# Performance work log

Hardware: AMD Instinct MI355X
Metric: run time of the kernel (lower is better)

## Reference

```python
import jax, jax.numpy as jnp
from jax import lax

D_MODEL = 1024
BATCH = 8
SEQ = 2048
DEPTH = 1
DEC_BATCH = 128
DEC_SEQ = 4
PAST_LEN = 16384

RWKV_HEAD = 64
D_RWKV = D_MODEL // 2
N_RWKV_HEADS = D_RWKV // RWKV_HEAD
DECAY_LORA = 64
AAA_LORA = 64
GATE_LORA = 128
D_SHIFT = 3 * D_RWKV + DECAY_LORA + AAA_LORA + GATE_LORA
D_POOL = D_MODEL - D_RWKV
POOL_WINDOWS = (2, 4, 8, 16)
N_POOL_GROUPS = len(POOL_WINDOWS)
POOL_GROUP = D_POOL // N_POOL_GROUPS
POOL_BUF = max(POOL_WINDOWS) - 1
D_IN = D_SHIFT + D_POOL
N_KEYS = 128
N_EXPERTS = N_KEYS * N_KEYS
PEER_HEADS = 8
PEER_TOPK = 16
PEER_DK = 256
PEER_DK_HALF = PEER_DK // 2
PEER_BLOCK = 128
PLE_DIM = 256
NORM_EPS = 1e-6
LNX_EPS = 64e-5


def rmsnorm(x, g):
    xf = x.astype(jnp.float32)
    y = xf * lax.rsqrt(jnp.mean(xf * xf, axis=-1, keepdims=True) + NORM_EPS)
    return (y * g.astype(jnp.float32)).astype(x.dtype)


def wkv_scan(s0, r, w, k, v, kk, a):
    def step(s, inp):
        r_t, w_t, k_t, v_t, kk_t, a_t = inp
        s_kk = jnp.einsum('bhij,bhj->bhi', s, -kk_t)
        s = (s * w_t[:, :, None, :]
             + s_kk[..., None] * (kk_t * a_t)[:, :, None, :]
             + v_t[..., None] * k_t[:, :, None, :])
        return s, jnp.einsum('bhij,bhj->bhi', s, r_t)
    xs = tuple(jnp.moveaxis(t.astype(jnp.float32), 1, 0) for t in (r, w, k, v, kk, a))
    s_final, out = lax.scan(step, s0.astype(jnp.float32), xs)
    return jnp.moveaxis(out, 0, 1), s_final


def rwkv7_mix(z, shift_prev, s0, mu, decay_w0, decay_b, a_0, a_b, g_b, k_k, k_a, r_k, lnx_g, lnx_b):
    B, T, _ = z.shape
    z_prev = jnp.concatenate([shift_prev[:, None, :].astype(z.dtype), z[:, :-1]], axis=1)
    zs = z + (z_prev - z) * mu
    r = zs[..., :D_RWKV]
    k = zs[..., D_RWKV:2 * D_RWKV]
    v = zs[..., 2 * D_RWKV:3 * D_RWKV]
    o = 3 * D_RWKV
    zw = zs[..., o:o + DECAY_LORA]
    za = zs[..., o + DECAY_LORA:o + DECAY_LORA + AAA_LORA]
    zg = zs[..., o + DECAY_LORA + AAA_LORA:]
    w_log = -jax.nn.softplus(-(decay_w0 + jnp.tanh(zw) @ decay_b).astype(jnp.float32)) - 0.5
    decay = jnp.exp(-jnp.exp(w_log))
    a = jax.nn.sigmoid(a_0 + za @ a_b)
    g = jax.nn.sigmoid(zg) @ g_b

    def heads(t):
        return t.reshape(B, T, N_RWKV_HEADS, RWKV_HEAD)

    r, k, v, a, decay = heads(r), heads(k), heads(v), heads(a), heads(decay)
    kkf = (k * k_k.reshape(N_RWKV_HEADS, RWKV_HEAD)).astype(jnp.float32)
    kk = kkf / jnp.maximum(jnp.sqrt(jnp.sum(kkf * kkf, axis=-1, keepdims=True)), 1e-12)
    k = k * (1 + (a - 1) * k_a.reshape(N_RWKV_HEADS, RWKV_HEAD))
    out, s_final = wkv_scan(s0, r, decay, k, v, kk, a)
    mean = jnp.mean(out, axis=-1, keepdims=True)
    var = jnp.mean(jnp.square(out - mean), axis=-1, keepdims=True)
    out = ((out - mean) * lax.rsqrt(var + LNX_EPS)).reshape(B, T, D_RWKV)
    out = out * lnx_g.astype(jnp.float32) + lnx_b.astype(jnp.float32)
    bonus = jnp.sum((r * k * r_k).astype(jnp.float32), axis=-1, keepdims=True) * v.astype(jnp.float32)
    y = (out + bonus.reshape(B, T, D_RWKV)) * g.astype(jnp.float32)
    return y.astype(z.dtype), z[:, -1], s_final


def pool_mix(u, buf, start_pos, pool_w, pool_scale):
    B, T, _ = u.shape
    ext = jnp.concatenate([buf.astype(u.dtype), u], axis=1)
    c = jnp.cumsum(ext.astype(jnp.float32), axis=1)
    c = jnp.concatenate([jnp.zeros((B, 1, D_POOL), jnp.float32), c], axis=1)
    pos = start_pos + jnp.arange(T, dtype=jnp.int32)
    lo = POOL_BUF + 1
    diffs = []
    for gi, wdw in enumerate(POOL_WINDOWS):
        sl = slice(gi * POOL_GROUP, (gi + 1) * POOL_GROUP)
        s = c[:, lo:lo + T, sl] - c[:, lo - wdw:lo - wdw + T, sl]
        cnt = jnp.minimum(pos + 1, wdw).astype(jnp.float32)
        diffs.append(s / cnt[None, :, None] - u[:, :, sl].astype(jnp.float32))
    pooled = jnp.stack(diffs, axis=2)
    y = jnp.einsum('btgc,gcd->btgd', pooled, pool_w.astype(jnp.float32)).reshape(B, T, D_POOL)
    y = y * pool_scale.astype(jnp.float32)
    return y.astype(u.dtype), ext[:, -POOL_BUF:]


def peer_ffn(xn, wq, sub_keys, u_tab, v_tab):
    B, T, D = xn.shape
    flat = xn.reshape(-1, D)
    n = flat.shape[0]
    pad = (-n) % PEER_BLOCK
    blocks = jnp.pad(flat, ((0, pad), (0, 0))).reshape(-1, PEER_BLOCK, D)

    def block_fn(xb):
        q = (xb @ wq).reshape(PEER_BLOCK, PEER_HEADS, 2, PEER_DK_HALF)
        s1 = jnp.einsum('thc,nc->thn', q[:, :, 0], sub_keys[0])
        s2 = jnp.einsum('thc,nc->thn', q[:, :, 1], sub_keys[1])
        v1, i1 = lax.top_k(s1, PEER_TOPK)
        v2, i2 = lax.top_k(s2, PEER_TOPK)
        cand = (v1[..., :, None] + v2[..., None, :]).reshape(PEER_BLOCK, PEER_HEADS, PEER_TOPK * PEER_TOPK)
        sc, ci = lax.top_k(cand, PEER_TOPK)
        e1 = jnp.take_along_axis(i1, ci // PEER_TOPK, axis=-1)
        e2 = jnp.take_along_axis(i2, ci % PEER_TOPK, axis=-1)
        expert = e1 * N_KEYS + e2
        gate = jax.nn.softmax(sc.astype(jnp.float32), axis=-1)
        ue = jnp.take(u_tab, expert, axis=0)
        act = jax.nn.gelu(jnp.einsum('thkd,td->thk', ue, xb).astype(jnp.float32), approximate=False) * gate
        ve = jnp.take(v_tab, expert, axis=0)
        return jnp.einsum('thk,thkd->td', act.astype(xb.dtype), ve)

    out = lax.map(block_fn, blocks).reshape(-1, D)[:n]
    return out.reshape(B, T, D)


def hybrid_layer(x, p, start_pos, shift_prev, wkv_prev, pool_prev, lw):
    n1 = rmsnorm(x, lw['norm_mix_g'])
    z = n1 @ lw['w_in']
    y_r, shift_new, wkv_new = rwkv7_mix(
        z[..., :D_SHIFT], shift_prev, wkv_prev, lw['shift_mu'], lw['decay_w0'], lw['decay_b'],
        lw['a_0'], lw['a_b'], lw['g_b'], lw['k_k'], lw['k_a'], lw['r_k'], lw['lnx_g'], lw['lnx_b'])
    y_p, pool_new = pool_mix(z[..., D_SHIFT:], pool_prev, start_pos, lw['pool_w'], lw['pool_scale'])
    h = x + jnp.concatenate([y_r, y_p], axis=-1) @ lw['w_out']
    h = h + peer_ffn(rmsnorm(h, lw['norm_ffn_g']), lw['peer_wq'], lw['peer_keys'], lw['peer_u'], lw['peer_v'])
    gate = jax.nn.sigmoid((rmsnorm(h, lw['norm_ple_g']) @ lw['ple_gate_w']).astype(jnp.float32))
    h = h + ((p @ lw['ple_w']).astype(jnp.float32) * gate).astype(h.dtype)
    return h, shift_new, wkv_new, pool_new


def setup_inputs(seed: int = 0) -> dict:
    key = jax.random.key(seed)
    ks = list(jax.random.split(key, 40))

    def nrm(shape, scale):
        return scale * jax.random.normal(ks.pop(), shape, jnp.float32)

    def unif(shape, lo, hi):
        return jax.random.uniform(ks.pop(), shape, jnp.float32, lo, hi)

    L = DEPTH
    return {
        'x_prompt': nrm((BATCH, SEQ, D_MODEL), 1.0),
        'x_sample': nrm((DEC_BATCH, DEC_SEQ, D_MODEL), 1.0),
        'state_shift': nrm((L, DEC_BATCH, D_SHIFT), 1.0),
        'state_wkv': nrm((L, DEC_BATCH, N_RWKV_HEADS, RWKV_HEAD, RWKV_HEAD), 0.3),
        'state_pool': nrm((L, DEC_BATCH, POOL_BUF, D_POOL), 1.0),
        'p_prompt': nrm((L, BATCH, SEQ, PLE_DIM), 1.0),
        'p_sample': nrm((L, DEC_BATCH, DEC_SEQ, PLE_DIM), 1.0),
        'norm_mix_g': 1.0 + nrm((L, D_MODEL), 0.02),
        'w_in': nrm((L, D_MODEL, D_IN), D_MODEL ** -0.5),
        'shift_mu': unif((L, D_SHIFT), 0.0, 1.0),
        'decay_w0': unif((L, D_RWKV), -4.0, 0.0),
        'decay_b': nrm((L, DECAY_LORA, D_RWKV), 0.1 * DECAY_LORA ** -0.5),
        'a_0': nrm((L, D_RWKV), 0.1),
        'a_b': nrm((L, AAA_LORA, D_RWKV), 0.5 * AAA_LORA ** -0.5),
        'g_b': nrm((L, GATE_LORA, D_RWKV), GATE_LORA ** -0.5),
        'k_k': 0.85 + nrm((L, D_RWKV), 0.05),
        'k_a': 1.0 + nrm((L, D_RWKV), 0.05),
        'r_k': nrm((L, N_RWKV_HEADS, RWKV_HEAD), 0.1),
        'lnx_g': 1.0 + nrm((L, D_RWKV), 0.02),
        'lnx_b': nrm((L, D_RWKV), 0.01),
        'pool_w': nrm((L, N_POOL_GROUPS, POOL_GROUP, POOL_GROUP), POOL_GROUP ** -0.5),
        'pool_scale': 1.0 + nrm((L, D_POOL), 0.02),
        'w_out': nrm((L, D_MODEL, D_MODEL), 0.5 * D_MODEL ** -0.5),
        'norm_ffn_g': 1.0 + nrm((L, D_MODEL), 0.02),
        'peer_wq': nrm((L, D_MODEL, PEER_HEADS * PEER_DK), D_MODEL ** -0.5),
        'peer_keys': nrm((L, 2, N_KEYS, PEER_DK_HALF), PEER_DK_HALF ** -0.5),
        'peer_u': nrm((L, N_EXPERTS, D_MODEL), D_MODEL ** -0.5),
        'peer_v': nrm((L, N_EXPERTS, D_MODEL), 0.2),
        'norm_ple_g': 1.0 + nrm((L, D_MODEL), 0.02),
        'ple_w': nrm((L, PLE_DIM, D_MODEL), PLE_DIM ** -0.5),
        'ple_gate_w': nrm((L, D_MODEL, D_MODEL), D_MODEL ** -0.5),
        'final_norm_g': 1.0 + nrm((D_MODEL,), 0.02),
    }


def reference(x_prompt, x_sample, state_shift, state_wkv, state_pool, p_prompt, p_sample,
              norm_mix_g, w_in, shift_mu, decay_w0, decay_b, a_0, a_b, g_b, k_k, k_a, r_k,
              lnx_g, lnx_b, pool_w, pool_scale, w_out, norm_ffn_g, peer_wq, peer_keys,
              peer_u, peer_v, norm_ple_g, ple_w, ple_gate_w, final_norm_g):
    hp, hs = x_prompt, x_sample
    sh_p, wk_p, po_p, sh_s, wk_s, po_s = [], [], [], [], [], []
    for i in range(DEPTH):
        lw = dict(norm_mix_g=norm_mix_g[i], w_in=w_in[i], shift_mu=shift_mu[i], decay_w0=decay_w0[i],
                  decay_b=decay_b[i], a_0=a_0[i], a_b=a_b[i], g_b=g_b[i], k_k=k_k[i], k_a=k_a[i],
                  r_k=r_k[i], lnx_g=lnx_g[i], lnx_b=lnx_b[i], pool_w=pool_w[i], pool_scale=pool_scale[i],
                  w_out=w_out[i], norm_ffn_g=norm_ffn_g[i], peer_wq=peer_wq[i], peer_keys=peer_keys[i],
                  peer_u=peer_u[i], peer_v=peer_v[i], norm_ple_g=norm_ple_g[i], ple_w=ple_w[i],
                  ple_gate_w=ple_gate_w[i])
        hp, s1, s2, s3 = hybrid_layer(
            hp, p_prompt[i], 0,
            jnp.zeros((BATCH, D_SHIFT), hp.dtype),
            jnp.zeros((BATCH, N_RWKV_HEADS, RWKV_HEAD, RWKV_HEAD), jnp.float32),
            jnp.zeros((BATCH, POOL_BUF, D_POOL), hp.dtype), lw)
        sh_p.append(s1)
        wk_p.append(s2.astype(state_wkv.dtype))
        po_p.append(s3)
        hs, t1, t2, t3 = hybrid_layer(hs, p_sample[i], PAST_LEN, state_shift[i], state_wkv[i], state_pool[i], lw)
        sh_s.append(t1)
        wk_s.append(t2.astype(state_wkv.dtype))
        po_s.append(t3)
    y_prompt = rmsnorm(hp, final_norm_g)
    y_sample = rmsnorm(hs, final_norm_g)
    return (y_prompt, y_sample, jnp.stack(sh_p), jnp.stack(wk_p), jnp.stack(po_p),
            jnp.stack(sh_s), jnp.stack(wk_s), jnp.stack(po_s))
```

## Files before the change

### kernel.hip

```cpp
#include <hip/hip_runtime.h>
#include <hip/hip_bf16.h>
#include <hip/hip_cooperative_groups.h>
#include <stdint.h>
#include <cstdio>
namespace cg = cooperative_groups;

typedef __attribute__((ext_vector_type(8))) short bf16x8;
typedef __attribute__((ext_vector_type(4))) float f32x4;
typedef unsigned short bfraw;

#define NT 16896
#define NPR 16384
#define DM 1024
#define DIN 2304
#define DSH 1792
#define LDP 1088

struct Params {
  const float *x_prompt, *x_sample, *state_shift, *state_wkv, *state_pool, *p_prompt, *p_sample;
  const float *norm_mix_g, *w_in, *shift_mu, *decay_w0, *decay_b, *a_0, *a_b, *g_b, *k_k, *k_a, *r_k;
  const float *lnx_g, *lnx_b, *pool_w, *pool_scale, *w_out, *norm_ffn_g, *peer_wq, *peer_keys;
  const float *peer_u, *peer_v, *norm_ple_g, *ple_w, *ple_gate_w, *final_norm_g;
  float* out;
  bfraw *Wt_in, *Wt_out, *Wt_q, *Wt_pg, *Wt_ple, *Wt_dec, *Wt_a, *Wt_g, *Wt_pool;
  float *ssq1, *rstd2, *ssq3, *bonus;
  unsigned* bar;
  bfraw *regPQ;
  bfraw *regA;
  bfraw *regB;
  bfraw *regY;
  bfraw *regP;
  bfraw *regZ;
  int phase_lo, phase_hi;
};

#define O_Y 0
#define O_SHP 17301504
#define O_WKP 17315840
#define O_POP 17577984
#define O_SHS 17639424
#define O_WKS 17868800
#define O_POS 22063104

typedef float f32x2_ __attribute__((ext_vector_type(2)));
typedef __bf16 bf16x2_t __attribute__((ext_vector_type(2)));
__device__ __forceinline__ unsigned int pack2(float a, float b) {
  f32x2_ v = {a, b};
  bf16x2_t r = __builtin_convertvector(v, bf16x2_t);
  return __builtin_bit_cast(unsigned int, r);
}
__device__ __forceinline__ unsigned short f2bf(float f) { return (unsigned short)(pack2(f, 0.f) & 0xffffu); }
__device__ __forceinline__ float bf2f(unsigned short h) { return __uint_as_float(((unsigned int)h) << 16); }
__device__ __forceinline__ void unpack8(uint4 v, float* f) {
  f[0] = __uint_as_float(v.x << 16); f[1] = __uint_as_float(v.x & 0xffff0000u);
  f[2] = __uint_as_float(v.y << 16); f[3] = __uint_as_float(v.y & 0xffff0000u);
  f[4] = __uint_as_float(v.z << 16); f[5] = __uint_as_float(v.z & 0xffff0000u);
  f[6] = __uint_as_float(v.w << 16); f[7] = __uint_as_float(v.w & 0xffff0000u);
}
__device__ __forceinline__ uint4 pack8(const float* f) {
  uint4 v; v.x = pack2(f[0], f[1]); v.y = pack2(f[2], f[3]); v.z = pack2(f[4], f[5]); v.w = pack2(f[6], f[7]); return v;
}
__device__ __forceinline__ float wsum(float v) {
#pragma unroll
  for (int o = 32; o > 0; o >>= 1) v += __shfl_xor(v, o, 64);
  return v;
}
__device__ __forceinline__ float wmaxf(float v) {
#pragma unroll
  for (int o = 32; o > 0; o >>= 1) v = fmaxf(v, __shfl_xor(v, o, 64));
  return v;
}
__device__ __forceinline__ float sigmoidf_(float x) { return 1.f / (1.f + __expf(-x)); }

#define LROW 80
template <bool SEQ = false, class AL, class BL>
__device__ __forceinline__ void gemm_main(f32x4 (&acc)[4][4], AL aload, BL bload, int K, bfraw* sA, bfraw* sB) {
  int tid0_ = threadIdx.x; asm volatile("" : "+v"(tid0_));
  const int tid = tid0_, lane = tid & 63, wid = tid >> 6, wr = wid >> 1, wc = wid & 1, fr = lane & 15, fq = lane >> 4;
  uint4 ra0[4], rb0[4], ra1[4], rb1[4];
#define G_LOAD(ra_, rb_, kk_) _Pragma("unroll") for (int i = 0; i < 4; ++i) { int ch = tid + 256 * i; ra_[i] = aload(ch >> 3, (kk_) + (ch & 7) * 8); rb_[i] = bload(ch >> 3, (kk_) + (ch & 7) * 8); if (SEQ) __builtin_amdgcn_sched_barrier(0); }
#define G_STORE(ra_, rb_) _Pragma("unroll") for (int i = 0; i < 4; ++i) { int ch = tid + 256 * i; int r = ch >> 3, c = (ch & 7) * 8; *(uint4*)(sA + r * LROW + c) = ra_[i]; *(uint4*)(sB + r * LROW + c) = rb_[i]; }
#define G_COMPUTE _Pragma("unroll") for (int kk = 0; kk < 2; ++kk) { bf16x8 af[4], bfr[4]; \
        _Pragma("unroll") for (int m = 0; m < 4; ++m) af[m] = *(const bf16x8*)(sA + (wr * 64 + m * 16 + fr) * LROW + kk * 32 + fq * 8); \
        _Pragma("unroll") for (int n = 0; n < 4; ++n) bfr[n] = *(const bf16x8*)(sB + (wc * 64 + n * 16 + fr) * LROW + kk * 32 + fq * 8); \
      __builtin_amdgcn_s_setprio(1); \
      _Pragma("unroll") for (int m = 0; m < 4; ++m) _Pragma("unroll") for (int n = 0; n < 4; ++n) \
        acc[m][n] = __builtin_amdgcn_mfma_f32_16x16x32_bf16(af[m], bfr[n], acc[m][n], 0, 0, 0); \
      __builtin_amdgcn_s_setprio(0); }
  G_LOAD(ra0, rb0, 0)
  if (SEQ) {
#pragma unroll 1
    for (int k0 = 0; k0 < K; k0 += 64) {
      __syncthreads();
      G_STORE(ra0, rb0)
      __syncthreads();
      if (k0 + 64 < K) { G_LOAD(ra0, rb0, k0 + 64) }
      G_COMPUTE
    }
    __syncthreads();
    return;
  }
  if (K > 64) { G_LOAD(ra1, rb1, 64) }
#pragma unroll 1
  for (int k0 = 0; k0 < K; k0 += 128) {
    __syncthreads();
    G_STORE(ra0, rb0)
    __syncthreads();
    if (k0 + 128 < K) { G_LOAD(ra0, rb0, k0 + 128) }
// ... 445 lines not shown
#pragma unroll
    for (int nt = 0; nt < 2; ++nt) {
      bf16x8 yb = *(const bf16x8*)(NakT + (nt * 16 + fr) * 40 + fq * 8);
      f32x4 acc = MFMA16(xv, yb, z4);
#pragma unroll
      for (int jj = 0; jj < 4; ++jj) VN[(16 * w + fq * 4 + jj) * 40 + nt * 16 + fr] = f2bf(acc[jj]);
    }
  }
  if (w == 0 && lane < 32) {
    float Tr[32];
#pragma unroll
    for (int t = 0; t < 32; ++t) {
      float a0 = (lane == t) ? 1.f : 0.f, a1 = 0.f, a2 = 0.f, a3 = 0.f;
#pragma unroll
      for (int q = 0; q < (t + 3) / 4; ++q) {
        float4 nv = *(const float4*)(NabT + t * 32 + q * 4);
        a0 -= Tr[q * 4] * nv.x;
        if (q * 4 + 1 < t) a1 -= Tr[q * 4 + 1] * nv.y;
        if (q * 4 + 2 < t) a2 -= Tr[q * 4 + 2] * nv.z;
        if (q * 4 + 3 < t) a3 -= Tr[q * 4 + 3] * nv.w;
      }
      float acc = (a0 + a1) + (a2 + a3);
      Tr[t] = acc;
      Tt[t * 40 + lane] = f2bf(acc);
    }
  }
  __syncthreads();
  bf16x8 xn, xd;
  {
    bf16x8 xa = *(const bf16x8*)(AhT + (16 * w + fr) * 40 + fq * 8);
    bf16x8 xvn = *(const bf16x8*)(VN + (16 * w + fr) * 40 + fq * 8);
#pragma unroll
    for (int nt = 0; nt < 2; ++nt) {
      bf16x8 yb = *(const bf16x8*)(Tt + (nt * 16 + fr) * 40 + fq * 8);
      f32x4 aA = MFMA16(xa, yb, z4), aD = MFMA16(xvn, yb, z4);
#pragma unroll
      for (int jj = 0; jj < 4; ++jj) {
        nAt[(16 * w + fq * 4 + jj) * 40 + nt * 16 + fr] = f2bf(-aA[jj]);
        nD0[(16 * w + fq * 4 + jj) * 40 + nt * 16 + fr] = f2bf(-aD[jj]);
      }
    }
    __builtin_amdgcn_wave_barrier();
    xn = *(const bf16x8*)(nAt + (16 * w + fr) * 40 + fq * 8);
    xd = *(const bf16x8*)(nD0 + (16 * w + fr) * 40 + fq * 8);
  }
  char* pq = (char*)P.regPQ + (size_t)unit * 12288;
  char* lo = (char*)P.out + (size_t)unit * 12288;
  bfraw* PmT = (bfraw*)pq; bfraw* QT = (bfraw*)(pq + 8192);
  uint2* Lb = (uint2*)lo; uint2* Ob = (uint2*)(lo + 8192);
#pragma unroll
  for (int nt = 0; nt < 2; ++nt) {
    bf16x8 ymb = *(const bf16x8*)(MbrT + (nt * 16 + fr) * 40 + fq * 8), ymk = *(const bf16x8*)(MkrT + (nt * 16 + fr) * 40 + fq * 8);
    f32x4 aQ = MFMA16(xn, ymb, z4);
    f32x4 aO = MFMA16(xv, ymk, z4); aO = MFMA16(xd, ymb, aO);
    int tt = nt * 16 + fr; float q[4];
#pragma unroll
    for (int jj = 0; jj < 4; ++jj) q[jj] = aQ[jj] + bf2f(Rh[tt * 72 + 16 * w + fq * 4 + jj]);
    uint2 o; o.x = pack2(q[0], q[1]); o.y = pack2(q[2], q[3]);
    *(uint2*)(QT + tt * 64 + 16 * w + fq * 4) = o;
    uint2 o2; o2.x = pack2(aO[0], aO[1]); o2.y = pack2(aO[2], aO[3]);
    Ob[(w * 2 + nt) * 64 + lane] = o2;
  }
#pragma unroll
  for (int nt = 0; nt < 4; ++nt) {
    bf16x8 ybB, ybK;
#pragma unroll
    for (int e = 0; e < 8; ++e) { ybB[e] = (short)Bh[(fq * 8 + e) * 72 + nt * 16 + fr]; ybK[e] = (short)Kh[(fq * 8 + e) * 72 + nt * 16 + fr]; }
    f32x4 aP = MFMA16(xn, ybB, z4);
    f32x4 aL = MFMA16(xv, ybK, z4); aL = MFMA16(xd, ybB, aL);
    int jp = nt * 16 + fr; float gc = gC[jp]; float pm[4], l[4];
#pragma unroll
    for (int jj = 0; jj < 4; ++jj) { int j = 16 * w + fq * 4 + jj; pm[jj] = gc * ((j == jp ? 1.f : 0.f) + aP[jj]); l[jj] = gc * aL[jj]; }
    uint2 o; o.x = pack2(pm[0], pm[1]); o.y = pack2(pm[2], pm[3]);
    *(uint2*)(PmT + jp * 64 + 16 * w + fq * 4) = o;
    uint2 o2; o2.x = pack2(l[0], l[1]); o2.y = pack2(l[2], l[3]);
    Lb[(w * 4 + nt) * 64 + lane] = o2;
  }
}

__device__ __forceinline__ f32x4 unpack4(uint2 u) {
  f32x4 r; r[0] = __uint_as_float(u.x << 16); r[1] = __uint_as_float(u.x & 0xffff0000u); r[2] = __uint_as_float(u.y << 16); r[3] = __uint_as_float(u.y & 0xffff0000u); return r;
}
struct SeqOps { bf16x8 pm[4][2]; bf16x8 qt[2][2]; uint2 l[4]; uint2 o0[2]; };
__device__ __forceinline__ void seq_load(const Params& P, int bh, int c, int w, int lane, SeqOps& o) {
  const int fr = lane & 15, fq = lane >> 4;
  const int unit = bh * 64 + (c < 63 ? c : 63);
  const char* pq = (const char*)P.regPQ + (size_t)unit * 12288; const char* lo = (const char*)P.out + (size_t)unit * 12288;
  const bfraw* PmT = (const bfraw*)pq; const bfraw* QT = (const bfraw*)(pq + 8192);
  const uint2* Lb = (const uint2*)lo; const uint2* Ob = (const uint2*)(lo + 8192);
#pragma unroll
  for (int nt = 0; nt < 4; ++nt)
#pragma unroll
    for (int ks = 0; ks < 2; ++ks) o.pm[nt][ks] = *(const bf16x8*)(PmT + (nt * 16 + fr) * 64 + ks * 32 + fq * 8);
#pragma unroll
  for (int nt = 0; nt < 2; ++nt)
#pragma unroll
    for (int ks = 0; ks < 2; ++ks) o.qt[nt][ks] = *(const bf16x8*)(QT + (nt * 16 + fr) * 64 + ks * 32 + fq * 8);
#pragma unroll
  for (int nt = 0; nt < 4; ++nt) o.l[nt] = Lb[(w * 4 + nt) * 64 + lane];
#pragma unroll
  for (int nt = 0; nt < 2; ++nt) o.o0[nt] = Ob[(w * 2 + nt) * 64 + lane];
}
__device__ __forceinline__ void seq_step(const Params& P, int b, int h, int c, int w, int lane, float* strip, f32x4 (&S)[4], const SeqOps& o) {
  const int fr = lane & 15, fq = lane >> 4;
  bfraw* Oraw = (bfraw*)((char*)P.out + 50331648);
  __builtin_amdgcn_wave_barrier();
#pragma unroll
  for (int nt = 0; nt < 4; ++nt)
#pragma unroll
    for (int jj = 0; jj < 4; ++jj) strip[(fq * 4 + jj) * 68 + nt * 16 + fr] = S[nt][jj];
  __builtin_amdgcn_wave_barrier();
  bf16x8 xh[2], xl[2];
#pragma unroll
  for (int ks = 0; ks < 2; ++ks) {
    float4 p0 = *(const float4*)(strip + fr * 68 + ks * 32 + fq * 8), p1 = *(const float4*)(strip + fr * 68 + ks * 32 + fq * 8 + 4);
    float xs[8] = {p0.x, p0.y, p0.z, p0.w, p1.x, p1.y, p1.z, p1.w};
    unsigned int hp[4], lp[4];
#pragma unroll
    for (int e = 0; e < 4; ++e) {
      hp[e] = pack2(xs[2 * e], xs[2 * e + 1]);
      lp[e] = pack2(xs[2 * e] - __uint_as_float(hp[e] << 16), xs[2 * e + 1] - __uint_as_float(hp[e] & 0xffff0000u));
    }
    xh[ks] = __builtin_bit_cast(bf16x8, make_uint4(hp[0], hp[1], hp[2], hp[3]));
    xl[ks] = __builtin_bit_cast(bf16x8, make_uint4(lp[0], lp[1], lp[2], lp[3]));
  }
  f32x4 aO[2];
#pragma unroll
  for (int nt = 0; nt < 2; ++nt) {
    aO[nt] = unpack4(o.o0[nt]);
#pragma unroll
    for (int ks = 0; ks < 2; ++ks) { aO[nt] = MFMA16(xh[ks], o.qt[nt][ks], aO[nt]); aO[nt] = MFMA16(xl[ks], o.qt[nt][ks], aO[nt]); }
  }
#pragma unroll
  for (int nt = 0; nt < 4; ++nt) {
    f32x4 aS = unpack4(o.l[nt]);
#pragma unroll
    for (int ks = 0; ks < 2; ++ks) { aS = MFMA16(xh[ks], o.pm[nt][ks], aS); aS = MFMA16(xl[ks], o.pm[nt][ks], aS); }
    S[nt] = aS;
  }
  const int tok0 = b * 2048 + c * 32;
#pragma unroll
  for (int nt = 0; nt < 2; ++nt) {
    uint2 ov; ov.x = pack2(aO[nt][0], aO[nt][1]); ov.y = pack2(aO[nt][2], aO[nt][3]);
    *(uint2*)(Oraw + (size_t)(tok0 + nt * 16 + fr) * 512 + h * 64 + 16 * w + fq * 4) = ov;
  }
}
__device__ void wkv_seq(const Params& P, int bh, char* smem) {
  const int tid = threadIdx.x, lane = tid & 63, w = tid >> 6, fr = lane & 15, fq = lane >> 4;
  float* strip = (float*)smem + w * 16 * 68;
  const int b = bh >> 3, h = bh & 7;
  f32x4 S[4];
#pragma unroll
  for (int nt = 0; nt < 4; ++nt) S[nt] = f32x4{0.f, 0.f, 0.f, 0.f};
  SeqOps o0, o1, o2;
  seq_load(P, bh, 0, w, lane, o0);
  seq_load(P, bh, 1, w, lane, o1);
#pragma unroll 1
  for (int c = 0; c < 66; c += 3) {
    seq_load(P, bh, c + 2, w, lane, o2);
    seq_step(P, b, h, c, w, lane, strip, S, o0);
    seq_load(P, bh, c + 3, w, lane, o0);
    if (c + 1 < 64) seq_step(P, b, h, c + 1, w, lane, strip, S, o1);
    seq_load(P, bh, c + 4, w, lane, o1);
    if (c + 2 < 64) seq_step(P, b, h, c + 2, w, lane, strip, S, o2);
  }
  float* so = P.out + O_WKP + ((size_t)bh * 64) * 64;
#pragma unroll
  for (int nt = 0; nt < 4; ++nt)
#pragma unroll
    for (int jj = 0; jj < 4; ++jj) so[(16 * w + fq * 4 + jj) * 64 + nt * 16 + fr] = S[nt][jj];
}

__device__ __forceinline__ int next_job(unsigned* ctr, float* sred) {
  __syncthreads();
  if (threadIdx.x == 0) ((int*)sred)[200] = (int)atomicAdd(ctr, 1u);
  __syncthreads();
  return ((int*)sred)[200];
}

__device__ void phase3a(const Params& P, char* smem) {
  for (int unit = blockIdx.x; unit < 4096; unit += gridDim.x) wkv_chunk_pre(P, unit, smem);
}

__device__ void phase3b(const Params& P, char* smem, float* sred) {
  int wid = threadIdx.x >> 6;
  bfraw* sA = (bfraw*)smem; bfraw* sB = sA + 128 * LROW;
  if (blockIdx.x < 64) { wkv_seq(P, blockIdx.x, smem); return; }
  const int nb = gridDim.x - 64;
  for (int job = blockIdx.x - 64; job < 256; job += nb) wkv_direct(P, 64 + job * 4 + wid, (float*)smem + wid * 320);
  __syncthreads();
  for (int job = (blockIdx.x - 64 + nb - (256 % nb)) % nb; job < 528; job += nb) {
    int rt = job >> 2, gi = job & 3; int row0 = rt * 128;
    f32x4 acc[4][4]; ZERO_ACC(acc)
    float* sS = (float*)smem;
    gemm_main(acc, PlainLoad{P.regP + (size_t)row0 * 512 + gi * 128, 512}, PlainLoad{P.Wt_pool + (size_t)gi * 16384, 128}, 128, sA, sB);
    acc_to_lds(acc, sS);
#pragma unroll 4
    for (int i = 0; i < 16; ++i) { SEG_VARS(i) int c = gi * 128 + c4;
      float4 ps = *(const float4*)(P.pool_scale + c);
      uint2 o; o.x = pack2(v.x * ps.x, v.y * ps.y); o.y = pack2(v.z * ps.z, v.w * ps.w);
      *(uint2*)(P.regY + (size_t)(row0 + row) * 1024 + 512 + c) = o; }
  }
  __syncthreads();
  for (int job = (blockIdx.x - 64 + 2 * nb - ((256 + 528) % nb)) % nb; job < N_LATE_PREP; job += nb) { __syncthreads(); late_prep_job(P, job < 512 ? 576 + job : job - 512, smem); }
}

__device__ void phase3c(const Params& P) {
  const int lane = threadIdx.x & 63, wid = threadIdx.x >> 6;
  const bfraw* Oraw = (const bfraw*)((const char*)P.out + 50331648);
  const bfraw* Gg = P.regB + (size_t)NT * 512;
  const int c0 = lane * 8, hd = lane >> 3;
  float mu[8], lg[8], lb[8];
  { float4 a = *(const float4*)(P.shift_mu + 1024 + c0), c = *(const float4*)(P.shift_mu + 1024 + c0 + 4);
    mu[0] = a.x; mu[1] = a.y; mu[2] = a.z; mu[3] = a.w; mu[4] = c.x; mu[5] = c.y; mu[6] = c.z; mu[7] = c.w;
    a = *(const float4*)(P.lnx_g + c0); c = *(const float4*)(P.lnx_g + c0 + 4);
    lg[0] = a.x; lg[1] = a.y; lg[2] = a.z; lg[3] = a.w; lg[4] = c.x; lg[5] = c.y; lg[6] = c.z; lg[7] = c.w;
    a = *(const float4*)(P.lnx_b + c0); c = *(const float4*)(P.lnx_b + c0 + 4);
    lb[0] = a.x; lb[1] = a.y; lb[2] = a.z; lb[3] = a.w; lb[4] = c.x; lb[5] = c.y; lb[6] = c.z; lb[7] = c.w; }
#pragma unroll 2
  for (int tau = blockIdx.x * 4 + wid; tau < NPR; tau += gridDim.x * 4) {
    const bool first = (tau & 2047) == 0;
    float o[8], zv[8], pv[8], g[8];
    unpack8(*(const uint4*)(Oraw + (size_t)tau * 512 + c0), o);
    unpack8(*(const uint4*)(P.regZ + (size_t)tau * DIN + 1024 + c0), zv);
    unpack8(*(const uint4*)(P.regZ + (size_t)(first ? tau : tau - 1) * DIN + 1024 + c0), pv);
    unpack8(*(const uint4*)(Gg + (size_t)tau * 512 + c0), g);
    const float bon = P.bonus[(size_t)tau * 8 + hd];
    float sm = 0.f;
#pragma unroll
    for (int i = 0; i < 8; ++i) sm += o[i];
    sm += __shfl_xor(sm, 1, 64); sm += __shfl_xor(sm, 2, 64); sm += __shfl_xor(sm, 4, 64);
    const float mean = sm * (1.f / 64.f);
    float sq = 0.f;
#pragma unroll
    for (int i = 0; i < 8; ++i) { o[i] -= mean; sq += o[i] * o[i]; }
    sq += __shfl_xor(sq, 1, 64); sq += __shfl_xor(sq, 2, 64); sq += __shfl_xor(sq, 4, 64);
    const float rs = rsqrtf(sq * (1.f / 64.f) + 64e-5f);
    float y[8];
#pragma unroll
    for (int i = 0; i < 8; ++i) {
      float p = first ? 0.f : pv[i];
      float v = zv[i] + (p - zv[i]) * mu[i];
      y[i] = (o[i] * rs * lg[i] + lb[i] + bon * v) * g[i];
    }
    *(uint4*)(P.regY + (size_t)tau * 1024 + c0) = pack8(y);
  }
}

__device__ __forceinline__ int filler_rank(int nbusy_lr, int& nfill) {
  const int b = blockIdx.x;
  if (gridDim.x != 512) { nfill = gridDim.x; return b; }
  const int x = b & 7, lr = b >> 3;
  nfill = 512 - 4 * nbusy_lr;
  if (x < 4 && lr < nbusy_lr) return -1;
  const int busy_before = lr < nbusy_lr ? 4 * lr + 4 : 4 * nbusy_lr;
  return b - busy_before;
}

__device__ void phase4(const Params& P, char* smem, float* sred) {
  bfraw* sA = (bfraw*)smem; bfraw* sB = sA + 128 * LROW;
  bfraw* hb = P.regA;
  const int NG = 132 * 8, NCONV = 8192;
  for (int it = 0;; ++it) {
    {
      int rt, ct; if (!xcd_job(it, 8, 8, rt, ct)) break; int row0 = rt * 128, col0 = ct * 128;
      f32x4 acc[4][4]; ZERO_ACC(acc)
      gemm_main(acc, PlainLoad{P.regY + (size_t)row0 * 1024, 1024}, PlainLoad{P.Wt_out + (size_t)col0 * 1024, 1024}, 1024, sA, sB);
      float* sS = (float*)smem;
      acc_to_lds(acc, sS);
#pragma unroll 4
      for (int i = 0; i < 16; ++i) { SEG_VARS(i)
        int tau = row0 + row, c = col0 + c4;
        float4 xv = *(const float4*)(xrow(P, tau) + c);
        float4 h; h.x = xv.x + v.x; h.y = xv.y + v.y; h.z = xv.z + v.z; h.w = xv.w + v.w;
        *(float4*)(P.out + (size_t)tau * 1024 + c) = h;
        uint2 o; o.x = pack2(h.x, h.y); o.y = pack2(h.z, h.w);
        *(uint2*)(hb + (size_t)tau * 1024 + c) = o;
        float ss = h.x * h.x + h.y * h.y + h.z * h.z + h.w * h.w;
        ss += __shfl_xor(ss, 1, 64); ss += __shfl_xor(ss, 2, 64); ss += __shfl_xor(ss, 4, 64); ss += __shfl_xor(ss, 8, 64); ss += __shfl_xor(ss, 16, 64);
        if ((etid_ & 31) == 0) P.ssq1[(size_t)ct * NT + tau] = ss; }
    }
  }
  int nfill4; const int fr4 = filler_rank(8, nfill4);
  for (int job0 = NG + fr4 * 4; fr4 >= 0 && job0 < NG + NCONV; job0 += nfill4 * 4) {
    int job = job0;
    for (int jq = 0; jq < 4; ++jq, ++job) {
      size_t e0 = ((size_t)(job - NG) * 256 + threadIdx.x) * 16;
// ... 244 lines not shown
  }
}


#define XB_TMO      128
#define XB_XCNT(j)  (256  + 64 * (j))
#define XB_XSUB(j)  (1280 + 64 * (j))
#define XB_XGEN(j)  (2304 + 64 * (j))
#define XB_TOP      3328
#define XB_TOPGEN   3392
#define XCD_BAR_WORDS 3456
#define XB_SPIN_CAP (1u << 18)
#define LAS __attribute__((address_space(3)))
__device__ __forceinline__ unsigned xb_ld(unsigned* p)              { return __hip_atomic_load(p, __ATOMIC_RELAXED, __HIP_MEMORY_SCOPE_AGENT); }
__device__ __forceinline__ unsigned xb_add(unsigned* p, unsigned v) { return __hip_atomic_fetch_add(p, v, __ATOMIC_RELAXED, __HIP_MEMORY_SCOPE_AGENT); }
__device__ __forceinline__ unsigned xb_xcc_id() { return (unsigned)__builtin_amdgcn_s_getreg((3 << 11) | 20) & 0xFu; }
#define XB_SPIN(cond, bar) do { unsigned _sp = 0; while (cond) { __builtin_amdgcn_s_sleep(1); \
    if ((++_sp & 255u) == 0u) { if (xb_ld(&(bar)[XB_TMO])) break; if (_sp > XB_SPIN_CAP) { atomicAdd(&(bar)[XB_TMO], 1u); break; } } } } while (0)
struct XcdBarrier { unsigned* bar; unsigned x; volatile LAS unsigned* st; };
__device__ __forceinline__ XcdBarrier xcd_barrier_post(unsigned* bar, volatile LAS unsigned* st) {
    XcdBarrier b; b.bar = bar; b.x = xb_xcc_id(); b.st = st;
    if (threadIdx.x == 0) (void)xb_add(&bar[XB_XCNT(b.x)], 1u);
    return b;
}
__device__ __forceinline__ void xcd_barrier_complete(unsigned* bar, unsigned x, unsigned& nloc, unsigned& nx) {
    const unsigned G = gridDim.x * gridDim.y * gridDim.z;
    unsigned sum, cnt, mine, sp = 0u;
    for (;;) {
        sum = 0u; cnt = 0u; mine = 0u;
#pragma unroll
        for (unsigned j = 0; j < 16; ++j) { const unsigned c = xb_ld(&bar[XB_XCNT(j)]); sum += c; cnt += (c > 0u) ? 1u : 0u; mine = (j == x) ? c : mine; }
        if (sum == G) break;
        __builtin_amdgcn_s_sleep(1);
        if ((++sp & 255u) == 0u) { if (xb_ld(&bar[XB_TMO])) break; if (sp > XB_SPIN_CAP) { atomicAdd(&bar[XB_TMO], 1u); break; } }
    }
    nloc = mine > 0u ? mine : 1u; nx = cnt > 0u ? cnt : 1u;
}
__device__ __forceinline__ void xcd_barrier(const XcdBarrier& b) {
    asm volatile("s_waitcnt vmcnt(0)" ::: "memory");
    __syncthreads();
    if (threadIdx.x == 0) {
        unsigned* bar = b.bar;
        __builtin_amdgcn_s_waitcnt(0);
        unsigned nloc = b.st[0], nx = b.st[1];
        if (nloc == 0u) { xcd_barrier_complete(bar, b.x, nloc, nx); b.st[0] = nloc; b.st[1] = nx; }
        const unsigned old = xb_add(&bar[XB_XSUB(b.x)], 1u);
        const unsigned gen = old / nloc;
        if (old + 1u == (gen + 1u) * nloc) {
            __builtin_amdgcn_fence(__ATOMIC_RELEASE, "agent");
            asm volatile("s_waitcnt vmcnt(0)" ::: "memory");
            const unsigned og = xb_add(&bar[XB_TOP], 1u);
            const unsigned tg = og / nx;
            if (og + 1u == (tg + 1u) * nx) xb_add(&bar[XB_TOPGEN], 1u);
            else XB_SPIN(xb_ld(&bar[XB_TOPGEN]) == tg, bar);
            __builtin_amdgcn_fence(__ATOMIC_ACQUIRE, "agent");
            xb_add(&bar[XB_XGEN(b.x)], 1u);
            asm volatile("s_waitcnt vmcnt(0)" ::: "memory");
        } else {
            XB_SPIN(xb_ld(&bar[XB_XGEN(b.x)]) == gen, bar);
            __builtin_amdgcn_fence(__ATOMIC_ACQUIRE, "agent");
            asm volatile("s_waitcnt vmcnt(0)" ::: "memory");
        }
    }
    __syncthreads();
}

__global__ void __launch_bounds__(256, 2) mega(Params P) {
  __shared__ __attribute__((aligned(16))) char smem[65536];
  __shared__ float sred[256];
  cg::grid_group grid = cg::this_grid();
  __shared__ uint4 xb_words;
  if (threadIdx.x == 0) xb_words = make_uint4(0u, 0u, 0u, 0u);
  __syncthreads();
  XcdBarrier xb = xcd_barrier_post(P.bar, (volatile LAS unsigned*)&xb_words);
  if (P.phase_hi > 1000) grid.sync();
#ifndef REPMASK
#define REPMASK 0
#endif
#define RUNPH(n, call) if (P.phase_lo <= n && n < P.phase_hi) { call; if ((REPMASK >> n) & 1) { call; } if (n + 1 < P.phase_hi) xcd_barrier(xb); }
  RUNPH(0, phase0(P, smem))
  RUNPH(1, phase1(P, smem))
  RUNPH(2, phase2(P, smem))
  RUNPH(3, phase3a(P, smem))
  RUNPH(4, phase3b(P, smem, sred))
  RUNPH(5, phase3c(P))
  RUNPH(6, phase4(P, smem, sred))
  RUNPH(7, phase5(P, smem, sred))
#ifdef DRYPEER
  phase6(P, smem, P.phase_hi < 100);
#endif
  RUNPH(8, phase6(P, smem))
  RUNPH(9, phase7(P, smem, sred))
  RUNPH(10, phase8(P))
}

extern "C" void kernel_launch(void* const* d_in, const int* in_sizes, int n_in, void* d_out, int out_size, void* d_ws, size_t ws_size,
                              hipStream_t stream) {
  static int grid_blocks = 0;
  if (!grid_blocks) {
    int dev = 0, cus = 0, per_cu = 0;
    hipGetDevice(&dev);
    hipDeviceGetAttribute(&cus, hipDeviceAttributeMultiprocessorCount, dev);
    hipOccupancyMaxActiveBlocksPerMultiprocessor(&per_cu, mega, 256, 0);
    if (per_cu > 2) per_cu = 2;
    grid_blocks = cus * per_cu;
  }
  Params P{};
  const float** pf = (const float**)&P;
  for (int i = 0; i < 32; ++i) pf[i] = (const float*)d_in[i];
  P.out = (float*)d_out;
  char* w = (char*)d_ws; size_t off = 0;
  auto take = [&](size_t bytes) { char* p = w + off; off += (bytes + 255) & ~(size_t)255; return p; };
  P.Wt_in = (bfraw*)take((size_t)2304 * LDP * 2);
  P.Wt_out = (bfraw*)take((size_t)1024 * 1024 * 2);
  P.Wt_q = (bfraw*)take((size_t)2048 * 1024 * 2);
  P.Wt_pg = (bfraw*)take((size_t)1024 * 1024 * 2);
  P.Wt_ple = (bfraw*)take((size_t)1024 * 256 * 2);
  P.Wt_dec = (bfraw*)take((size_t)512 * 64 * 2);
  P.Wt_a = (bfraw*)take((size_t)512 * 64 * 2);
  P.Wt_g = (bfraw*)take((size_t)512 * 128 * 2);
  P.Wt_pool = (bfraw*)take((size_t)4 * 128 * 128 * 2);
  P.ssq1 = (float*)take((size_t)8 * NT * 4);
  P.rstd2 = (float*)take((size_t)NT * 4);
  P.ssq3 = (float*)take((size_t)8 * NT * 4);
  P.regA = (bfraw*)take((size_t)NT * LDP * 2);
  P.regB = (bfraw*)take((size_t)NT * 1024 * 2);
  P.regY = (bfraw*)take((size_t)NT * 1024 * 2);
  P.bar = (unsigned*)take((size_t)4096 * 4);
  P.bonus = (float*)take((size_t)NPR * 8 * 4);
  P.regPQ = (bfraw*)take((size_t)4096 * 12288);
  P.regP = (bfraw*)take((size_t)NT * 512 * 2);
  P.regZ = (bfraw*)take((size_t)NT * 2304 * 2);
  P.phase_lo = 0; P.phase_hi = 11;
  hipMemsetAsync(P.bar, 0, 4096 * 4, stream);
  void* args[] = {&P};
  hipError_t e = hipLaunchCooperativeKernel((void*)mega, dim3(grid_blocks), dim3(256), args, 0, stream);
  if (e != hipSuccess) fprintf(stderr, "cooperative launch failed: %s (grid %d)\n", hipGetErrorString(e), grid_blocks);
}
```

Before: 1.495 ms.

## Split WKV sequential scan into two halves overlapped with chunk precompute

The 64-chunk sequential RWKV state scan is split across two phases. The first half of the chunks is precomputed, then scanned by 64 blocks while the other blocks precompute the second half and run the pool GEMMs. The intermediate state is saved to a reused scratch buffer. The late-prep work is replaced by an MFMA fold of the PEER query weights with the product keys plus a transpose pass. The cost is one extra grid barrier, a state spill and reload, and aliasing of Sbuf onto ssq1, which could be a correctness risk if ssq1 is still live.

```diff
diff --git a/kernel.hip b/kernel.hip
--- a/kernel.hip
+++ b/kernel.hip
@@ -23,7 +23,7 @@
   const float *peer_u, *peer_v, *norm_ple_g, *ple_w, *ple_gate_w, *final_norm_g;
   float* out;
   bfraw *Wt_in, *Wt_out, *Wt_q, *Wt_pg, *Wt_ple, *Wt_dec, *Wt_a, *Wt_g, *Wt_pool;
-  float *ssq1, *rstd2, *ssq3, *bonus;
+  float *ssq1, *rstd2, *ssq3, *bonus, *Sbuf;
   unsigned* bar;
   bfraw *regPQ;
   bfraw *regA;
@@ -635,9 +635,9 @@
   f32x4 r; r[0] = __uint_as_float(u.x << 16); r[1] = __uint_as_float(u.x & 0xffff0000u); r[2] = __uint_as_float(u.y << 16); r[3] = __uint_as_float(u.y & 0xffff0000u); return r;
 }
 struct SeqOps { bf16x8 pm[4][2]; bf16x8 qt[2][2]; uint2 l[4]; uint2 o0[2]; };
-__device__ __forceinline__ void seq_load(const Params& P, int bh, int c, int w, int lane, SeqOps& o) {
+__device__ __forceinline__ void seq_load(const Params& P, int bh, int c, int w, int lane, SeqOps& o, int cmax = 63) {
   const int fr = lane & 15, fq = lane >> 4;
-  const int unit = bh * 64 + (c < 63 ? c : 63);
+  const int unit = bh * 64 + (c < cmax ? c : cmax);
   const char* pq = (const char*)P.regPQ + (size_t)unit * 12288; const char* lo = (const char*)P.out + (size_t)unit * 12288;
   const bfraw* PmT = (const bfraw*)pq; const bfraw* QT = (const bfraw*)(pq + 8192);
   const uint2* Lb = (const uint2*)lo; const uint2* Ob = (const uint2*)(lo + 8192);
@@ -698,24 +698,31 @@
     *(uint2*)(Oraw + (size_t)(tok0 + nt * 16 + fr) * 512 + h * 64 + 16 * w + fq * 4) = ov;
   }
 }
-__device__ void wkv_seq(const Params& P, int bh, char* smem) {
+__device__ void wkv_seq(const Params& P, int bh, char* smem, int c0, int c1) {
   const int tid = threadIdx.x, lane = tid & 63, w = tid >> 6, fr = lane & 15, fq = lane >> 4;
   float* strip = (float*)smem + w * 16 * 68;
   const int b = bh >> 3, h = bh & 7;
+  f32x4* sb = (f32x4*)P.Sbuf + ((size_t)(bh * 4 + w) * 4) * 64 + lane;
   f32x4 S[4];
 #pragma unroll
-  for (int nt = 0; nt < 4; ++nt) S[nt] = f32x4{0.f, 0.f, 0.f, 0.f};
+  for (int nt = 0; nt < 4; ++nt) S[nt] = (c0 == 0) ? f32x4{0.f, 0.f, 0.f, 0.f} : sb[nt * 64];
+  const int cm = c1 - 1;
   SeqOps o0, o1, o2;
-  seq_load(P, bh, 0, w, lane, o0);
-  seq_load(P, bh, 1, w, lane, o1);
+  seq_load(P, bh, c0, w, lane, o0, cm);
+  seq_load(P, bh, c0 + 1, w, lane, o1, cm);
 #pragma unroll 1
-  for (int c = 0; c < 66; c += 3) {
-    seq_load(P, bh, c + 2, w, lane, o2);
+  for (int c = c0; c < c1; c += 3) {
+    seq_load(P, bh, c + 2, w, lane, o2, cm);
     seq_step(P, b, h, c, w, lane, strip, S, o0);
-    seq_load(P, bh, c + 3, w, lane, o0);
-    if (c + 1 < 64) seq_step(P, b, h, c + 1, w, lane, strip, S, o1);
-    seq_load(P, bh, c + 4, w, lane, o1);
-    if (c + 2 < 64) seq_step(P, b, h, c + 2, w, lane, strip, S, o2);
+    seq_load(P, bh, c + 3, w, lane, o0, cm);
+    if (c + 1 < c1) seq_step(P, b, h, c + 1, w, lane, strip, S, o1);
+    seq_load(P, bh, c + 4, w, lane, o1, cm);
+    if (c + 2 < c1) seq_step(P, b, h, c + 2, w, lane, strip, S, o2);
+  }
+  if (c1 < 64) {
+#pragma unroll
+    for (int nt = 0; nt < 4; ++nt) sb[nt * 64] = S[nt];
+    return;
   }
   float* so = P.out + O_WKP + ((size_t)bh * 64) * 64;
 #pragma unroll
@@ -723,26 +730,16 @@
 #pragma unroll
     for (int jj = 0; jj < 4; ++jj) so[(16 * w + fq * 4 + jj) * 64 + nt * 16 + fr] = S[nt][jj];
 }
-
-__device__ __forceinline__ int next_job(unsigned* ctr, float* sred) {
-  __syncthreads();
-  if (threadIdx.x == 0) ((int*)sred)[200] = (int)atomicAdd(ctr, 1u);
-  __syncthreads();
-  return ((int*)sred)[200];
-}
-
 __device__ void phase3a(const Params& P, char* smem) {
-  for (int unit = blockIdx.x; unit < 4096; unit += gridDim.x) wkv_chunk_pre(P, unit, smem);
-}
-
-__device__ void phase3b(const Params& P, char* smem, float* sred) {
-  int wid = threadIdx.x >> 6;
+  for (int u = blockIdx.x; u < 2048; u += gridDim.x) wkv_chunk_pre(P, (u >> 5) * 64 + (u & 31), smem);
+}
+__device__ void phase3x(const Params& P, char* smem) {
+  if (blockIdx.x < 64) { wkv_seq(P, blockIdx.x, smem, 0, 32); return; }
+  const int nb = gridDim.x - 64;
   bfraw* sA = (bfraw*)smem; bfraw* sB = sA + 128 * LROW;
-  if (blockIdx.x < 64) { wkv_seq(P, blockIdx.x, smem); return; }
-  const int nb = gridDim.x - 64;
-  for (int job = blockIdx.x - 64; job < 256; job += nb) wkv_direct(P, 64 + job * 4 + wid, (float*)smem + wid * 320);
-  __syncthreads();
-  for (int job = (blockIdx.x - 64 + nb - (256 % nb)) % nb; job < 528; job += nb) {
+  for (int u = blockIdx.x - 64; u < 2048; u += nb) wkv_chunk_pre(P, (u >> 5) * 64 + 32 + (u & 31), smem);
+  __syncthreads();
+  for (int job = (blockIdx.x - 64 + nb - (2048 % nb)) % nb; job < 528; job += nb) {
     int rt = job >> 2, gi = job & 3; int row0 = rt * 128;
     f32x4 acc[4][4]; ZERO_ACC(acc)
     float* sS = (float*)smem;
@@ -754,8 +751,41 @@
       uint2 o; o.x = pack2(v.x * ps.x, v.y * ps.y); o.y = pack2(v.z * ps.z, v.w * ps.w);
       *(uint2*)(P.regY + (size_t)(row0 + row) * 1024 + 512 + c) = o; }
   }
-  __syncthreads();
-  for (int job = (blockIdx.x - 64 + 2 * nb - ((256 + 528) % nb)) % nb; job < N_LATE_PREP; job += nb) { __syncthreads(); late_prep_job(P, job < 512 ? 576 + job : job - 512, smem); }
+}
+
+struct F32Load {
+  const float* base; int ld;
+  __device__ __forceinline__ uint4 operator()(int r, int k) const {
+    const float* p = base + (size_t)r * ld + k;
+    float4 a = *(const float4*)p, c = *(const float4*)(p + 4);
+    uint4 o; o.x = pack2(a.x, a.y); o.y = pack2(a.z, a.w); o.z = pack2(c.x, c.y); o.w = pack2(c.z, c.w); return o;
+  }
+};
+__device__ void fold_job_mfma(const Params& P, int job, char* smem) {
+  bfraw* sA = (bfraw*)smem; bfraw* sB = sA + 128 * LROW;
+  const int hp = job >> 3, k0 = (job & 7) * 128, p = hp & 1;
+  f32x4 acc[4][4]; ZERO_ACC(acc)
+  float* sS = (float*)smem;
+  gemm_main(acc, F32Load{P.peer_keys + (size_t)p * 128 * 128, 128}, F32Load{P.peer_wq + (size_t)k0 * 2048 + hp * 128, 2048}, 128, sA, sB);
+  acc_to_lds(acc, sS);
+#pragma unroll 4
+  for (int i = 0; i < 16; ++i) { SEG_VARS(i)
+    float4 g = *(const float4*)(P.norm_ffn_g + k0 + c4);
+    uint2 o; o.x = pack2(v.x * g.x, v.y * g.y); o.y = pack2(v.z * g.z, v.w * g.w);
+    *(uint2*)(P.Wt_q + (size_t)(hp * 128 + row) * 1024 + k0 + c4) = o; }
+}
+
+__device__ void phase3b(const Params& P, char* smem, float* sred) {
+  int wid = threadIdx.x >> 6;
+  bfraw* sA = (bfraw*)smem; bfraw* sB = sA + 128 * LROW;
+  if (blockIdx.x < 64) { wkv_seq(P, blockIdx.x, smem, 32, 64); return; }
+  const int nb = gridDim.x - 64;
+  for (int job = blockIdx.x - 64; job < 256; job += nb) wkv_direct(P, 64 + job * 4 + wid, (float*)smem + wid * 320);
+  __syncthreads();
+  __syncthreads();
+  for (int job = (blockIdx.x - 64 + nb - (256 % nb)) % nb; job < 128; job += nb) fold_job_mfma(P, job, smem);
+  __syncthreads();
+  for (int job = (blockIdx.x - 64 + 2 * nb - ((256 + 128) % nb)) % nb; job < 576; job += nb) { __syncthreads(); prep_transpose(P, 576 + job, (float*)smem); }
 }
 
 __device__ void phase3c(const Params& P) {
@@ -1166,16 +1196,14 @@
   RUNPH(1, phase1(P, smem))
   RUNPH(2, phase2(P, smem))
   RUNPH(3, phase3a(P, smem))
-  RUNPH(4, phase3b(P, smem, sred))
-  RUNPH(5, phase3c(P))
-  RUNPH(6, phase4(P, smem, sred))
-  RUNPH(7, phase5(P, smem, sred))
-#ifdef DRYPEER
-  phase6(P, smem, P.phase_hi < 100);
-#endif
-  RUNPH(8, phase6(P, smem))
-  RUNPH(9, phase7(P, smem, sred))
-  RUNPH(10, phase8(P))
+  RUNPH(4, phase3x(P, smem))
+  RUNPH(5, phase3b(P, smem, sred))
+  RUNPH(6, phase3c(P))
+  RUNPH(7, phase4(P, smem, sred))
+  RUNPH(8, phase5(P, smem, sred))
+  RUNPH(9, phase6(P, smem))
+  RUNPH(10, phase7(P, smem, sred))
+  RUNPH(11, phase8(P))
 }
 
 extern "C" void kernel_launch(void* const* d_in, const int* in_sizes, int n_in, void* d_out, int out_size, void* d_ws, size_t ws_size,
@@ -1207,6 +1235,7 @@
   P.ssq1 = (float*)take((size_t)8 * NT * 4);
   P.rstd2 = (float*)take((size_t)NT * 4);
   P.ssq3 = (float*)take((size_t)8 * NT * 4);
+  P.Sbuf = P.ssq1;
   P.regA = (bfraw*)take((size_t)NT * LDP * 2);
   P.regB = (bfraw*)take((size_t)NT * 1024 * 2);
   P.regY = (bfraw*)take((size_t)NT * 1024 * 2);
@@ -1215,7 +1244,7 @@
   P.regPQ = (bfraw*)take((size_t)4096 * 12288);
   P.regP = (bfraw*)take((size_t)NT * 512 * 2);
   P.regZ = (bfraw*)take((size_t)NT * 2304 * 2);
-  P.phase_lo = 0; P.phase_hi = 11;
+  P.phase_lo = 0; P.phase_hi = 12;
   hipMemsetAsync(P.bar, 0, 4096 * 4, stream);
   void* args[] = {&P};
   hipError_t e = hipLaunchCooperativeKernel((void*)mega, dim3(grid_blocks), dim3(256), args, 0, stream);
```

Measured after the change: 1.492 ms. Within noise of the previous version (-0.2%).
